# Performance work log

Hardware: AMD Instinct MI355X
Metric: run time of the kernel (lower is better)

## Reference

```python
"""Two-layer hybrid decoder trunk with parallel head groups (Hymba-style integration).

Each layer (sandwich-normalised, Gemma-2 style):
  a   = RMSNorm_pre_mix(x)
  z   = a @ w_in  -> columns split into [c_q | c_kv | k_rope | u_pool]
  A   = multi-head latent attention (DeepSeek-V3 style, causal) from c_q, c_kv, k_rope
  P   = multi-scale causal pooling mixer (PoolFormer style) from u_pool
  x   = x + RMSNorm_post_mix(concat([A, P]) @ w_out)
  x   = x + RMSNorm_post_ffn(SwiGLU(RMSNorm_pre_ffn(x)))

Inputs:  x (BATCH, SEQ, D_MODEL) float32, positions (BATCH, SEQ) int32, per-layer
         parameters stacked along a leading DEPTH axis.
Output:  (BATCH, SEQ, D_MODEL) residual stream after DEPTH layers.
"""
import jax, jax.numpy as jnp
from jax import lax

D_MODEL = 4096
BATCH = 2
SEQ = 8192
DEPTH = 2

N_HEADS = 16
QK_NOPE_DIM = 128
QK_ROPE_DIM = 64
V_HEAD_DIM = 128
Q_LORA_RANK = 896
KV_LORA_RANK = 512
MLA_WIDTH = N_HEADS * V_HEAD_DIM
ATTN_SCALE = (QK_NOPE_DIM + QK_ROPE_DIM) ** -0.5
ROPE_THETA = 10000.0
Q_BLOCK = 128

POOL_WINDOWS = (2, 4, 8, 16)
POOL_GROUPS = len(POOL_WINDOWS)
POOL_WIDTH = D_MODEL - MLA_WIDTH
POOL_GROUP_DIM = POOL_WIDTH // POOL_GROUPS

MIX_WIDTH = MLA_WIDTH + POOL_WIDTH
IN_DIM = Q_LORA_RANK + KV_LORA_RANK + QK_ROPE_DIM + POOL_WIDTH

D_FF = -(-8 * D_MODEL // (3 * 256)) * 256
NORM_EPS = 1e-6


def rmsnorm(x, g):
    xf = x.astype(jnp.float32)
    y = xf * lax.rsqrt(jnp.mean(xf * xf, axis=-1, keepdims=True) + NORM_EPS)
    return y.astype(x.dtype) * g


def rope_tables(positions, dtype):
    inv_freq = ROPE_THETA ** (-jnp.arange(0, QK_ROPE_DIM, 2, dtype=jnp.float32) / QK_ROPE_DIM)
    ang = positions.astype(jnp.float32)[..., None] * inv_freq
    return jnp.cos(ang).astype(dtype), jnp.sin(ang).astype(dtype)


def apply_rope(t, cos, sin):
    half = QK_ROPE_DIM // 2
    t1, t2 = t[..., :half], t[..., half:]
    return jnp.concatenate([t1 * cos - t2 * sin, t2 * cos + t1 * sin], axis=-1)


def causal_mla_attention(q_nope, q_rope, k_nope, k_rope, v):
    B, S, H, _ = q_nope.shape
    nb = S // Q_BLOCK
    k_idx = jnp.arange(S)

    def to_blocks(t):
        return t.reshape(B, nb, Q_BLOCK, *t.shape[2:]).swapaxes(0, 1)

    def block(args):
        qn, qr, start = args
        s = (jnp.einsum('bqhd,bkhd->bhqk', qn, k_nope, preferred_element_type=jnp.float32)
             + jnp.einsum('bqhr,bkr->bhqk', qr, k_rope, preferred_element_type=jnp.float32)) * ATTN_SCALE
        q_idx = start + jnp.arange(Q_BLOCK)
        mask = k_idx[None, :] <= q_idx[:, None]
        p = jax.nn.softmax(jnp.where(mask, s, -jnp.inf), axis=-1)
        return jnp.einsum('bhqk,bkhd->bqhd', p.astype(v.dtype), v)

    out = lax.map(block, (to_blocks(q_nope), to_blocks(q_rope), jnp.arange(nb) * Q_BLOCK))
    return out.swapaxes(0, 1).reshape(B, S, H, V_HEAD_DIM)


def multiscale_pool(u, pool_w, pool_scale):
    B, S, _ = u.shape
    groups = u.astype(jnp.float32).reshape(B, S, POOL_GROUPS, POOL_GROUP_DIM)
    cs = jnp.cumsum(groups, axis=1)
    t = jnp.arange(S)
    diffs = []
    for g, w in enumerate(POOL_WINDOWS):
        c = cs[:, :, g]
        lag = jnp.pad(c, ((0, 0), (w, 0), (0, 0)))[:, :S]
        cnt = jnp.minimum(t + 1, w).astype(jnp.float32)[None, :, None]
        diffs.append((c - lag) / cnt - groups[:, :, g])
    d = jnp.stack(diffs, axis=2).astype(u.dtype)
    y = jnp.einsum('bsgc,gcd->bsgd', d, pool_w).reshape(B, S, POOL_WIDTH)
    return y * pool_scale


def hybrid_mixer(a, cos, sin, w_in, q_norm, w_q_up, kv_norm, w_kv_up, pool_w, pool_scale, w_out):
    B, S, _ = a.shape
    z = a @ w_in
    o1 = Q_LORA_RANK
    o2 = o1 + KV_LORA_RANK
    o3 = o2 + QK_ROPE_DIM
    c_q, c_kv, k_rope, u = z[..., :o1], z[..., o1:o2], z[..., o2:o3], z[..., o3:]
    q = (rmsnorm(c_q, q_norm) @ w_q_up).reshape(B, S, N_HEADS, QK_NOPE_DIM + QK_ROPE_DIM)
    q_nope = q[..., :QK_NOPE_DIM]
    q_rope = apply_rope(q[..., QK_NOPE_DIM:], cos[:, :, None, :], sin[:, :, None, :])
    k_rope = apply_rope(k_rope, cos, sin)
    kv = (rmsnorm(c_kv, kv_norm) @ w_kv_up).reshape(B, S, N_HEADS, QK_NOPE_DIM + V_HEAD_DIM)
    k_nope, v = kv[..., :QK_NOPE_DIM], kv[..., QK_NOPE_DIM:]
    attn = causal_mla_attention(q_nope, q_rope, k_nope, k_rope, v).reshape(B, S, MLA_WIDTH)
    pool = multiscale_pool(u, pool_w, pool_scale)
    return jnp.concatenate([attn, pool], axis=-1) @ w_out


def swiglu(h, w_gate, w_up, w_down):
    return (jax.nn.silu(h @ w_gate) * (h @ w_up)) @ w_down


def setup_inputs(seed: int = 0) -> dict:
    key = jax.random.key(seed)
    ks = jax.random.split(key, 20)

    def w(k, shape, fan_in):
        return jax.random.normal(k, shape, jnp.float32) * fan_in ** -0.5

    def gain(k, shape):
        return 1.0 + 0.02 * jax.random.normal(k, shape, jnp.float32)

    x = jax.random.normal(ks[0], (BATCH, SEQ, D_MODEL), jnp.float32)
    offsets = jax.random.randint(ks[1], (BATCH, 1), 0, 1024, dtype=jnp.int32)
    positions = offsets + jnp.arange(SEQ, dtype=jnp.int32)[None, :]
    return {
        "x": x,
        "positions": positions,
        "w_in": w(ks[2], (DEPTH, D_MODEL, IN_DIM), D_MODEL),
        "q_norm": gain(ks[3], (DEPTH, Q_LORA_RANK)),
        "w_q_up": w(ks[4], (DEPTH, Q_LORA_RANK, N_HEADS * (QK_NOPE_DIM + QK_ROPE_DIM)), Q_LORA_RANK),
        "kv_norm": gain(ks[5], (DEPTH, KV_LORA_RANK)),
        "w_kv_up": w(ks[6], (DEPTH, KV_LORA_RANK, N_HEADS * (QK_NOPE_DIM + V_HEAD_DIM)), KV_LORA_RANK),
        "pool_w": w(ks[7], (DEPTH, POOL_GROUPS, POOL_GROUP_DIM, POOL_GROUP_DIM), POOL_GROUP_DIM),
        "pool_scale": gain(ks[8], (DEPTH, POOL_WIDTH)),
        "w_out": w(ks[9], (DEPTH, MIX_WIDTH, D_MODEL), MIX_WIDTH),
        "norm_pre_mix": gain(ks[10], (DEPTH, D_MODEL)),
        "norm_post_mix": gain(ks[11], (DEPTH, D_MODEL)),
        "norm_pre_ffn": gain(ks[12], (DEPTH, D_MODEL)),
        "norm_post_ffn": gain(ks[13], (DEPTH, D_MODEL)),
        "w_gate": w(ks[14], (DEPTH, D_MODEL, D_FF), D_MODEL),
        "w_up": w(ks[15], (DEPTH, D_MODEL, D_FF), D_MODEL),
        "w_down": w(ks[16], (DEPTH, D_FF, D_MODEL), D_FF),
    }


def reference(x, positions, w_in, q_norm, w_q_up, kv_norm, w_kv_up, pool_w, pool_scale, w_out,
              norm_pre_mix, norm_post_mix, norm_pre_ffn, norm_post_ffn, w_gate, w_up, w_down):
    cos, sin = rope_tables(positions, x.dtype)
    h = x
    for l in range(DEPTH):
        a = rmsnorm(h, norm_pre_mix[l])
        m = hybrid_mixer(a, cos, sin, w_in[l], q_norm[l], w_q_up[l], kv_norm[l], w_kv_up[l],
                         pool_w[l], pool_scale[l], w_out[l])
        h = h + rmsnorm(m, norm_post_mix[l])
        f = swiglu(rmsnorm(h, norm_pre_ffn[l]), w_gate[l], w_up[l], w_down[l])
        h = h + rmsnorm(f, norm_post_ffn[l])
    return h
```

## Files before the change

kernel.hip:

```cpp
#include <hip/hip_runtime.h>
#include <cstdio>
#include <cstdint>

constexpr int BATCH = 2, SEQ = 8192, M = BATCH * SEQ, DM = 4096, NH = 16;
constexpr int DNOPE = 128, DROPE = 64, DQK = 192, DV = 128;
constexpr int QLR = 896, KVLR = 512, IN_DIM = 3520, IN_PAD = 3584, POOLW = 2048, PGD = 512, DFF = 11008;
constexpr int QW = NH * DQK, KVW = NH * (DNOPE + DV);
constexpr int OQ = 0, OKV = QLR, OROPE = QLR + KVLR, OU = QLR + KVLR + DROPE;
constexpr float EPS = 1e-6f;
constexpr float QSCALE = 0.07216878364870322f * 1.4426950408889634f;

constexpr size_t MiB = 1u << 20;
constexpr size_t WS_CTL = 0, CTL_ZERO_BYTES = 64 * 1024;
constexpr size_t WS_RS = 512 * 1024;
constexpr size_t WS_ROPE = 1 * MiB;
constexpr size_t WS_W0 = 8 * MiB, W_LAYER = 330 * MiB;
constexpr size_t WO_IN = 0, WO_Q = 28 * MiB, WO_KV = 34 * MiB, WO_POOL = 38 * MiB, WO_OUT = 40 * MiB, WO_GU = 72 * MiB, WO_DN = 244 * MiB;
constexpr size_t WS_A = 668 * MiB;
constexpr size_t WS_MB = 796 * MiB;
constexpr size_t WS_ACT = 924 * MiB;
constexpr size_t WS_Z = 924 * MiB;
constexpr size_t WS_CQN = 1036 * MiB;
constexpr size_t WS_CKVN = 1064 * MiB;
constexpr size_t WS_KROPE = 1080 * MiB;
constexpr size_t WS_DP = 1082 * MiB;
constexpr size_t WS_Q = 1146 * MiB;
constexpr size_t WS_KIMG = 1268 * MiB;
constexpr size_t WS_VIMG = 1332 * MiB;
constexpr size_t WS_CAT = 1396 * MiB;
constexpr size_t WS_END = 1524 * MiB;
static_assert(WS_Q + (size_t)M * QW * 2 <= WS_ACT + (size_t)M * DFF * 2 && WS_ACT + (size_t)M * DFF * 2 <= WS_KIMG, "ws map");

constexpr int CW_TMO = 0, CW_BAR = 4096;

constexpr int RING_BYTES = 131072, LDSCTL_OFF = RING_BYTES, MISC_OFF = LDSCTL_OFF + 320, LDS_BYTES = 147456;
constexpr int NWAVES = 8;

#define GAS __attribute__((address_space(1)))
#define LAS __attribute__((address_space(3)))
typedef unsigned short bf16_t;
typedef unsigned v4u __attribute__((ext_vector_type(4)));
typedef unsigned v2u __attribute__((ext_vector_type(2)));
typedef float f32x4 __attribute__((ext_vector_type(4)));
typedef float f32x16 __attribute__((ext_vector_type(16)));
typedef short bf16x8 __attribute__((ext_vector_type(8)));
typedef short s16x4 __attribute__((ext_vector_type(4)));
#define LDS_WAIT() asm volatile("s_waitcnt lgkmcnt(0)" ::: "memory")

__device__ __forceinline__ unsigned cvt_pk_bf16(float lo, float hi) { unsigned r; asm volatile("v_cvt_pk_bf16_f32 %0, %1, %2" : "=v"(r) : "v"(lo), "v"(hi)); return r; }
__device__ __forceinline__ unsigned f2bf(float f) { unsigned u = __builtin_bit_cast(unsigned, f); return (u + 0x7fffu + ((u >> 16) & 1u)) >> 16; }
__device__ __forceinline__ unsigned pk2(float lo, float hi) { return f2bf(lo) | (f2bf(hi) << 16); }
__device__ __forceinline__ float bflo(unsigned w) { return __uint_as_float(w << 16); }
__device__ __forceinline__ float bfhi(unsigned w) { return __uint_as_float(w & 0xffff0000u); }
__device__ __forceinline__ float bf2f(unsigned short b) { return __uint_as_float(((unsigned)b) << 16); }
__device__ __forceinline__ float wave_sum(float v) {
#pragma unroll
    for (int o = 1; o < 64; o <<= 1) v += __shfl_xor(v, o);
    return v;
}

namespace pg8 {
#define PG8_LAS __attribute__((address_space(3)))
typedef unsigned u32x4 __attribute__((ext_vector_type(4)));
constexpr int BM = 256, BK = 64, HALF = 128, HTB = HALF * BK * 2, STAGE_BYTES = 8 * HTB, NXCD = 8, WGM = 8;

__host__ __device__ __forceinline__ int lds_byte(int r, int c) { const int st = (r >> 4) * 2 + (c >> 5), rr = r & 15, cc = c & 31, ob = rr * 64 + cc * 2; return st * 1024 + (ob ^ (((ob >> 9) & 1) << 5)); }
__host__ __device__ __forceinline__ void stage_rc(int b, int& R, int& C) { const int st = b / 1024, sb = b % 1024, swz = sb ^ (((sb >> 9) & 1) << 5); R = (st >> 1) * 16 + swz / 64; C = (st & 1) * 32 + (swz % 64) / 2; }
__host__ __device__ __forceinline__ int perm32(int rho) { const int n = rho >> 4, i = rho & 15; return 8 * (i >> 2) + 4 * n + (i & 3); }

struct Unit { int pm, pn; };
struct Gemm { const bf16_t* A; const bf16_t* Bt; int M, N, K, lda, agrp; };

struct StaticOrder {
    int nM, nN, nwg, G, c, wgm, rev = 0;
    __host__ __device__ void init(int M_, int N_, int G_, int c_, int wgm_ = WGM) { nM = M_ / BM; nN = N_ / BM; nwg = nM * nN; G = G_; c = c_; wgm = wgm_; }
    __host__ __device__ bool next(int i, Unit& u) const {
        const long L = (long)i * G + c; if (L >= nwg) return false;
        int wgid = (int)L; { const int q = nwg / NXCD, r = nwg % NXCD, xcd = wgid % NXCD, off = wgid / NXCD; wgid = (xcd < r ? xcd * (q + 1) : r * (q + 1) + (xcd - r) * q) + off; }
        const int nig = wgm * nN, gid = wgid / nig, fm = gid * wgm, gsz = (nM - fm) < wgm ? (nM - fm) : wgm;
        u.pm = fm + ((wgid % nig) % gsz); u.pn = (wgid % nig) / gsz; if (rev) u.pn = nN - 1 - u.pn; return true;
    }
};

__device__ __forceinline__ u32x4 pack8(const f32x4 a, const f32x4 b) { u32x4 w; w.x = cvt_pk_bf16(a[0], a[1]); w.y = cvt_pk_bf16(a[2], a[3]); w.z = cvt_pk_bf16(b[0], b[1]); w.w = cvt_pk_bf16(b[2], b[3]); return w; }

struct EpiStore {
    static constexpr bool PERM = true;
    bf16_t* O; int ldc; float scale; const float* rs;
    __device__ __forceinline__ void operator()(const f32x4 (&acc)[2][2][4][2], const Unit& u, int wr, int wc, int fr, int fq) const {
        const int row0 = u.pm * BM + wr * 64 + fr, col0 = u.pn * BM + wc * 32 + 8 * fq;
#pragma unroll
        for (int ai = 0; ai < 2; ++ai)
#pragma unroll
            for (int m = 0; m < 4; ++m) { const int row = row0 + ai * HALF + m * 16; bf16_t* rowp = O + (size_t)row * ldc + col0;
                const float s = rs ? scale * rs[row] : scale;
#pragma unroll
                for (int bj = 0; bj < 2; ++bj) *(u32x4*)(rowp + bj * HALF) = pack8(acc[ai][bj][m][0] * s, acc[ai][bj][m][1] * s); }
    }
};
struct EpiPool {
    static constexpr bool PERM = true;
    bf16_t* O; const float* ps;
    __device__ __forceinline__ void operator()(const f32x4 (&acc)[2][2][4][2], const Unit& u, int wr, int wc, int fr, int fq) const {
        const int row0 = u.pm * BM + wr * 64 + fr, col0 = u.pn * BM + wc * 32 + 8 * fq;
        f32x4 sv[2][2];
#pragma unroll
        for (int bj = 0; bj < 2; ++bj)
#pragma unroll
            for (int n = 0; n < 2; ++n) sv[bj][n] = *(const f32x4*)(ps + col0 + bj * HALF + 4 * n);
#pragma unroll
        for (int ai = 0; ai < 2; ++ai)
#pragma unroll
            for (int m = 0; m < 4; ++m) { bf16_t* rowp = O + (size_t)(row0 + ai * HALF + m * 16) * DM + POOLW + col0;
#pragma unroll
                for (int bj = 0; bj < 2; ++bj) *(u32x4*)(rowp + bj * HALF) = pack8(acc[ai][bj][m][0] * sv[bj][0], acc[ai][bj][m][1] * sv[bj][1]); }
    }
};
struct EpiKV {
    static constexpr bool PERM = true;
    unsigned char* kimg; unsigned char* vimg;
    __device__ __forceinline__ void operator()(const f32x4 (&acc)[2][2][4][2], const Unit& u, int wr, int wc, int fr, int fq) const {
        const int b = u.pm >> 5, pmm = u.pm & 31, h = u.pn;
#pragma unroll
        for (int ai = 0; ai < 2; ++ai)
#pragma unroll
            for (int m = 0; m < 4; ++m) {
                const int T = pmm * 4 + 2 * ai + wr, k = 16 * m + fr;
                const size_t tile = (size_t)((b * NH + h) * 128 + T) * 16384;
                *(u32x4*)(kimg + tile + (4 * wc + fq) * 1024 + k * 16) = pack8(acc[ai][0][m][0], acc[ai][0][m][1]);
                const int kk = k;
                *(u32x4*)(vimg + tile + ((kk >> 3) * 4 + wc) * 512 + ((kk & 7) * 32 + 8 * fq) * 2) = pack8(acc[ai][1][m][0], acc[ai][1][m][1]);
            }
    }
};
struct EpiSwiGLU {
    static constexpr bool PERM = true;
    bf16_t* O; const float* rs;
    __device__ __forceinline__ static float silu_mul(float g, float u) { const float e = __builtin_amdgcn_exp2f(g * -1.4426950408889634f); return g * __builtin_amdgcn_rcpf(1.0f + e) * u; }
    __device__ __forceinline__ void operator()(const f32x4 (&acc)[2][2][4][2], const Unit& u, int wr, int wc, int fr, int fq) const {
        const int row0 = u.pm * BM + wr * 64 + fr, col0 = u.pn * HALF + wc * 32 + 8 * fq;
#pragma unroll
        for (int ai = 0; ai < 2; ++ai)
#pragma unroll
            for (int m = 0; m < 4; ++m) { const int row = row0 + ai * HALF + m * 16; bf16_t* rowp = O + (size_t)row * DFF + col0;
                const float s = rs[row];
                f32x4 v0, v1;
#pragma unroll
                for (int j = 0; j < 4; ++j) { v0[j] = silu_mul(acc[ai][0][m][0][j] * s, acc[ai][1][m][0][j] * s); v1[j] = silu_mul(acc[ai][0][m][1][j] * s, acc[ai][1][m][1][j] * s); }
                *(u32x4*)rowp = pack8(v0, v1); }
    }
};

template <class Epi, bool ALIGN_EPI = true, bool SP2 = true>
__device__ __forceinline__ void gemm_phase(PG8_LAS unsigned char* lds, const Gemm g, const StaticOrder& S, const Epi& E) {
    int tid = threadIdx.x; asm volatile("" : "+v"(tid));
    const int wid = __builtin_amdgcn_readfirstlane(tid >> 6), lane = tid & 63, wr = wid >> 2, wc = wid & 3, fr = lane & 15, fq = lane >> 4;
    const int K = g.K, nt = K / BK, lda = g.lda;
    unsigned voffA[2], voffB[2];
#pragma unroll
    for (int i = 0; i < 2; ++i) { int R, C; stage_rc(tid * 16 + i * 8192, R, C); const int Rb = Epi::PERM ? ((R & ~31) + perm32(R & 31)) : R;
// ... 215 lines not shown
                                          const float* tab, bf16_t* O, LAS unsigned char* lds) {
    int tid = threadIdx.x; asm volatile("" : "+v"(tid));
    const int lane = tid & 63, l15 = lane & 15, g = lane >> 4; const int wid = __builtin_amdgcn_readfirstlane(tid >> 6);
    const int q0 = qb_ * 256; const long rowbase = (long)b * SEQ;
    const int NT = 4 * (qb_ + 1);
    const unsigned lds0 = (unsigned)(uintptr_t)lds;
    const unsigned char* kp = kimg + (size_t)((b * NH + h) * 128) * 16384 + (size_t)(2 * wid) * 1024 + lane * 16;
    const unsigned char* vp = vimg + (size_t)((b * NH + h) * 128) * 16384 + (size_t)(2 * wid) * 1024 + lane * 16;
    const unsigned char* rp = rimg + (size_t)(b * 128) * 8192 + (size_t)wid * 1024 + lane * 16;
#define DMA_TILE(T, slotoff) do { const unsigned d_ = (unsigned)__builtin_amdgcn_readfirstlane((int)(lds0 + (unsigned)(slotoff) + (unsigned)(2 * wid) * 1024u)); \
        const unsigned dr_ = (unsigned)__builtin_amdgcn_readfirstlane((int)(lds0 + (unsigned)(slotoff) + (unsigned)ROFF + (unsigned)wid * 1024u)); \
        const unsigned char* k_ = kp + (size_t)(T) * 16384; const unsigned char* v_ = vp + (size_t)(T) * 16384; \
        glds16(k_, d_); glds16(k_ + 1024, d_ + 1024u); glds16(rp + (size_t)(T) * 8192, dr_); glds16(v_, d_ + (unsigned)VOFF); glds16(v_ + 1024, d_ + (unsigned)VOFF + 1024u); } while (0)
    DMA_TILE(0, 0);
    bf16x8 qr[2][6];
#pragma unroll
    for (int qb = 0; qb < 2; ++qb) {
        const long qrow = rowbase + q0 + wid * 32 + 16 * qb + l15;
        const bf16_t* Qw = Q + qrow * QW + h * DQK;
#pragma unroll
        for (int ks = 0; ks < 6; ++ks) qr[qb][ks] = *(const bf16x8*)(Qw + ks * 32 + g * 8);
        const float* tr = tab + qrow * 64 + 8 * g;
        const f32x4 c0 = *(const f32x4*)(tr), c1 = *(const f32x4*)(tr + 4), s0 = *(const f32x4*)(tr + 32), s1 = *(const f32x4*)(tr + 36);
        const bf16x8 x1 = qr[qb][4], x2 = qr[qb][5];
        float o1[8], o2[8];
#pragma unroll
        for (int e = 0; e < 8; ++e) { const float a = bf2f((unsigned short)x1[e]), bb = bf2f((unsigned short)x2[e]); const float c = e < 4 ? c0[e & 3] : c1[e & 3], s = e < 4 ? s0[e & 3] : s1[e & 3];
            o1[e] = a * c - bb * s; o2[e] = bb * c + a * s; }
        v4u w1 = {cvt_pk(o1[0], o1[1]), cvt_pk(o1[2], o1[3]), cvt_pk(o1[4], o1[5]), cvt_pk(o1[6], o1[7])};
        v4u w2 = {cvt_pk(o2[0], o2[1]), cvt_pk(o2[2], o2[3]), cvt_pk(o2[4], o2[5]), cvt_pk(o2[6], o2[7])};
        qr[qb][4] = __builtin_bit_cast(bf16x8, w1); qr[qb][5] = __builtin_bit_cast(bf16x8, w2);
    }
#pragma unroll
    for (int qb = 0; qb < 2; ++qb)
#pragma unroll
        for (int ks = 0; ks < 6; ++ks) asm volatile("" : "+v"(qr[qb][ks]));
    float mref[2] = {0.f, 0.f}, l_reg[2] = {0.f, 0.f}; f32x4 o[8][2];
#pragma unroll
    for (int cb = 0; cb < 8; ++cb) { o[cb][0] = (f32x4){0.f, 0.f, 0.f, 0.f}; o[cb][1] = (f32x4){0.f, 0.f, 0.f, 0.f}; }
    f32x4 negm[2] = {(f32x4){0.f, 0.f, 0.f, 0.f}, (f32x4){0.f, 0.f, 0.f, 0.f}}; asm volatile("" : "+v"(negm[0]), "+v"(negm[1]));
    const int qrel0 = wid * 32 + l15;
    const lds_cptr kb0 = (lds_cptr)lds + g * 1024 + l15 * 16;
    const lds_cptr vb00 = (lds_cptr)lds + VOFF + (g >> 1) * 2048 + (g & 1) * 256 + (l15 >> 2) * 64 + (lane & 3) * 8;
    const bool young = wid >= 4;
    int sl = 0, sn = SLOTB;
    if (young) __builtin_amdgcn_s_setprio(1);
    ATT_WAIT_BAR(0);
    if (NT > 1) { DMA_TILE(1, sn); } sn = 2 * SLOTB;
#define ATT_STEP_BAR(t) do { ATT_WAIT_BAR(0); if ((t) + 2 < NT) { DMA_TILE((t) + 2, sn); } sn = (sn == (NSLOT - 1) * SLOTB) ? 0 : sn + SLOTB; } while (0)
#pragma unroll 1
    for (int t = 0; t < NT; ++t) {
        const bool live = !(t >= NT - 4 && 64 * (t - (NT - 4)) > 32 * wid + 31);
        if (live) {
            f32x4 s[4][2]; float alpha[2]; bf16x8 pa[2][2];
            qkt(s, kb0 + sl, qr, negm);
            const bool msk = t >= NT - 4 && 64 * (t - (NT - 4)) + 63 > 32 * wid;
            if (msk) cmask(s, t - (NT - 4), qrel0, g);
            bool redo = (t == 0);
            if (!redo) { redo = !softmax_fast(s, l_reg, pa);
                if (__builtin_expect(redo, 0)) { qkt(s, kb0 + sl, qr, negm); if (msk) cmask(s, t - (NT - 4), qrel0, g); } }
            if (__builtin_expect(redo, 0)) {
                softmax_exact(s, mref, negm, t == 0, l_reg, alpha, pa);
                if (__any(alpha[0] < 1.f || alpha[1] < 1.f)) {
#pragma unroll
                    for (int cb = 0; cb < 8; ++cb)
#pragma unroll
                        for (int r = 0; r < 4; ++r) { o[cb][0][r] *= alpha[0]; o[cb][1][r] *= alpha[1]; } } }
            SBAR();
            pv_tile(o, vb00 + sl, pa);
        }
        ATT_STEP_BAR(t);
        sl = (sl == (NSLOT - 1) * SLOTB) ? 0 : sl + SLOTB;
    }
#undef ATT_STEP_BAR
    if (young) __builtin_amdgcn_s_setprio(0);
#pragma unroll
    for (int qb = 0; qb < 2; ++qb) {
        float l = l_reg[qb]; l += __shfl_xor(l, 16); l += __shfl_xor(l, 32);
        const float rl = __builtin_amdgcn_rcpf(l);
        bf16_t* Ow = O + (size_t)(rowbase + q0 + wid * 32 + 16 * qb + l15) * DM + h * DV + 4 * g;
#pragma unroll
        for (int cb = 0; cb < 8; ++cb) { v2u w = {cvt_pk(o[cb][qb][0] * rl, o[cb][qb][1] * rl), cvt_pk(o[cb][qb][2] * rl, o[cb][qb][3] * rl)}; *(v2u*)(Ow + 16 * cb) = w; }
    }
#undef DMA_TILE
}
#undef SBAR
#undef ATT_WAIT_BAR
#undef MFMA16
}

#define XB_TMO      128
#define XB_XCNT(j)  (256  + 64 * (j))
#define XB_XSUB(j)  (1280 + 64 * (j))
#define XB_XGEN(j)  (2304 + 64 * (j))
#define XB_TOP      3328
#define XB_TOPGEN   3392
#define XCD_BAR_WORDS 3456
#define XB_SPIN_CAP (1u << 18)
__device__ __forceinline__ unsigned xb_ld(unsigned* p)              { return __hip_atomic_load(p, __ATOMIC_RELAXED, __HIP_MEMORY_SCOPE_AGENT); }
__device__ __forceinline__ unsigned xb_add(unsigned* p, unsigned v) { return __hip_atomic_fetch_add(p, v, __ATOMIC_RELAXED, __HIP_MEMORY_SCOPE_AGENT); }
__device__ __forceinline__ unsigned xb_xcc_id() { return (unsigned)__builtin_amdgcn_s_getreg((3 << 11) | 20) & 0xFu; }
#define XB_SPIN(cond, bar) do { unsigned _sp = 0; while (cond) { __builtin_amdgcn_s_sleep(1); \
    if ((++_sp & 255u) == 0u) { if (xb_ld(&(bar)[XB_TMO])) break; if (_sp > XB_SPIN_CAP) { atomicAdd(&(bar)[XB_TMO], 1u); break; } } } } while (0)
struct XcdBarrier { unsigned* bar; unsigned x; volatile LAS unsigned* st; };
__device__ __forceinline__ XcdBarrier xcd_barrier_post(unsigned* bar, volatile LAS unsigned* st) {
    XcdBarrier b; b.bar = bar; b.x = (unsigned)__builtin_amdgcn_readfirstlane((int)xb_xcc_id()); b.st = st;
    if (threadIdx.x == 0) (void)xb_add(&bar[XB_XCNT(b.x)], 1u);
    return b;
}
__device__ __forceinline__ void xcd_barrier_complete(unsigned* bar, unsigned x, unsigned& nloc, unsigned& nx) {
    const unsigned G = gridDim.x * gridDim.y * gridDim.z;
    unsigned sum, cnt, mine, sp = 0u;
    for (;;) {
        sum = 0u; cnt = 0u; mine = 0u;
#pragma unroll
        for (unsigned j = 0; j < 16; ++j) { const unsigned c = xb_ld(&bar[XB_XCNT(j)]); sum += c; cnt += (c > 0u) ? 1u : 0u; mine = (j == x) ? c : mine; }
        if (sum == G) break;
        __builtin_amdgcn_s_sleep(1);
        if ((++sp & 255u) == 0u) { if (xb_ld(&bar[XB_TMO])) break; if (sp > XB_SPIN_CAP) { atomicAdd(&bar[XB_TMO], 1u); break; } }
    }
    nloc = mine > 0u ? mine : 1u; nx = cnt > 0u ? cnt : 1u;
}
__device__ __forceinline__ void xcd_barrier(const XcdBarrier& b) {
    asm volatile("s_waitcnt vmcnt(0)" ::: "memory");
    __syncthreads();
    if (threadIdx.x == 0) {
        unsigned* bar = b.bar;
        __builtin_amdgcn_s_waitcnt(0);
        unsigned nloc = b.st[0], nx = b.st[1];
        if (nloc == 0u) { xcd_barrier_complete(bar, b.x, nloc, nx); b.st[0] = nloc; b.st[1] = nx; }
        const unsigned old = xb_add(&bar[XB_XSUB(b.x)], 1u);
        const unsigned gen = old / nloc;
        if (old + 1u == (gen + 1u) * nloc) {
            __builtin_amdgcn_fence(__ATOMIC_RELEASE, "agent");
            asm volatile("s_waitcnt vmcnt(0)" ::: "memory");
            const unsigned og = xb_add(&bar[XB_TOP], 1u);
            const unsigned tg = og / nx;
            if (og + 1u == (tg + 1u) * nx) xb_add(&bar[XB_TOPGEN], 1u);
            else XB_SPIN(xb_ld(&bar[XB_TOPGEN]) == tg, bar);
            __builtin_amdgcn_fence(__ATOMIC_ACQUIRE, "agent");
            xb_add(&bar[XB_XGEN(b.x)], 1u);
            asm volatile("s_waitcnt vmcnt(0)" ::: "memory");
        } else {
            XB_SPIN(xb_ld(&bar[XB_XGEN(b.x)]) == gen, bar);
            __builtin_amdgcn_fence(__ATOMIC_ACQUIRE, "agent");
            asm volatile("s_waitcnt vmcnt(0)" ::: "memory");
        }
    }
    __syncthreads();
}

__device__ __forceinline__ void group_barrier32(unsigned* cnt) {
    asm volatile("s_waitcnt vmcnt(0)" ::: "memory");
    __syncthreads();
    if (threadIdx.x == 0) {
        __builtin_amdgcn_fence(__ATOMIC_RELEASE, "agent");
        asm volatile("s_waitcnt vmcnt(0)" ::: "memory");
        const unsigned old = xb_add(cnt, 1u);
        const unsigned target = ((old >> 5) + 1u) << 5;
        unsigned sp = 0u; while (xb_ld(cnt) < target) { __builtin_amdgcn_s_sleep(1); if (++sp > (1u << 22)) break; }
        __builtin_amdgcn_fence(__ATOMIC_ACQUIRE, "agent");
        asm volatile("s_waitcnt vmcnt(0)" ::: "memory");
    }
    __syncthreads();
}

struct Ctx { int tid, lane, wave, gw, NGW, gtid, NT; LAS unsigned char* lds; };
__device__ __forceinline__ Ctx make_ctx(LAS unsigned char* lds) {
    Ctx C; int tid = threadIdx.x; asm volatile("" : "+v"(tid));
    C.tid = tid; C.lane = tid & 63; C.wave = __builtin_amdgcn_readfirstlane(tid >> 6);
    const int G = gridDim.x, bx = blockIdx.x; const int vcu = (G % 8 == 0) ? (bx % 8) * (G / 8) + bx / 8 : bx;
    C.gw = vcu * NWAVES + C.wave; C.NGW = G * NWAVES; C.gtid = vcu * (NWAVES * 64) + tid; C.NT = G * NWAVES * 64; C.lds = lds; return C;
}

__device__ __forceinline__ void transpose_item(const float* W, int ldw, int k0, int n0, bf16_t* WT, int ldk, int row_dst, LAS float* scr, int lane, const float* gain = nullptr) {
#pragma unroll 8
    for (int i = 0; i < 32; ++i) { const int kk = 2 * i + (lane >> 5); scr[kk * 33 + (lane & 31)] = W[(size_t)(k0 + kk) * ldw + n0 + (lane & 31)]; }
    const int c = lane & 7;
    f32x4 g0 = {1.f, 1.f, 1.f, 1.f}, g1 = g0;
    if (gain) { g0 = *(const GAS f32x4*)(gain + k0 + 8 * c); g1 = *(const GAS f32x4*)(gain + k0 + 8 * c + 4); }
    LDS_WAIT(); asm volatile("" ::: "memory");
#pragma unroll
    for (int j = 0; j < 4; ++j) { const int n = (lane >> 3) + 8 * j; const LAS float* s = scr + (8 * c) * 33 + n;
        v4u o; o.x = pk2(s[0 * 33] * g0.x, s[1 * 33] * g0.y); o.y = pk2(s[2 * 33] * g0.z, s[3 * 33] * g0.w); o.z = pk2(s[4 * 33] * g1.x, s[5 * 33] * g1.y); o.w = pk2(s[6 * 33] * g1.z, s[7 * 33] * g1.w);
        *(GAS v4u*)(WT + (size_t)(row_dst + n) * ldk + k0 + 8 * c) = o; }
    LDS_WAIT(); asm volatile("" ::: "memory");
}
struct WSrc { const float *w_in, *w_q, *w_kv, *pool_w, *w_out, *w_gate, *w_up, *w_down, *g_mix, *g_ffn; };
__device__ __forceinline__ void convert_weights(LAS unsigned char* lds_, const WSrc& S, unsigned char* wl) {
    const Ctx C = make_ctx(lds_);
    LAS float* scr = (LAS float*)(C.lds + C.wave * 16384);
    constexpr int I_IN = (DM / 64) * (IN_DIM / 32), I_Q = (QLR / 64) * (QW / 32), I_KV = (KVLR / 64) * (KVW / 32), I_P = 4 * (PGD / 64) * (PGD / 32), I_O = (DM / 64) * (DM / 32),
                  I_G = (DM / 64) * (DFF / 32), I_D = (DFF / 64) * (DM / 32);
    constexpr int NITEMS = I_IN + I_Q + I_KV + I_P + I_O + 2 * I_G + I_D;
    bf16_t* t_in = (bf16_t*)(wl + WO_IN); bf16_t* t_q = (bf16_t*)(wl + WO_Q); bf16_t* t_kv = (bf16_t*)(wl + WO_KV); bf16_t* t_p = (bf16_t*)(wl + WO_POOL);
    bf16_t* t_o = (bf16_t*)(wl + WO_OUT); bf16_t* t_gu = (bf16_t*)(wl + WO_GU); bf16_t* t_dn = (bf16_t*)(wl + WO_DN);
    for (int it = C.gw; it < NITEMS; it += C.NGW) {
        int r = it;
        if (r < I_IN) { const int nb = IN_DIM / 32, kb = r / nb, n0 = (r % nb) * 32; transpose_item(S.w_in, IN_DIM, kb * 64, n0, t_in, DM, n0, scr, C.lane, S.g_mix); continue; } r -= I_IN;
        if (r < I_Q) { const int nb = QW / 32, kb = r / nb, n0 = (r % nb) * 32; transpose_item(S.w_q, QW, kb * 64, n0, t_q, QLR, n0, scr, C.lane); continue; } r -= I_Q;
        if (r < I_KV) { const int nb = KVW / 32, kb = r / nb, n0 = (r % nb) * 32; transpose_item(S.w_kv, KVW, kb * 64, n0, t_kv, KVLR, n0, scr, C.lane); continue; } r -= I_KV;
        if (r < I_P) { const int per = (PGD / 64) * (PGD / 32), gi = r / per, rr = r % per, nb = PGD / 32, kb = rr / nb, n0 = (rr % nb) * 32;
            transpose_item(S.pool_w + (size_t)gi * PGD * PGD, PGD, kb * 64, n0, t_p, PGD, gi * PGD + n0, scr, C.lane); continue; } r -= I_P;
        if (r < I_O) { const int nb = DM / 32, kb = r / nb, n0 = (r % nb) * 32; transpose_item(S.w_out, DM, kb * 64, n0, t_o, DM, n0, scr, C.lane); continue; } r -= I_O;
        if (r < I_G) { const int nb = DFF / 32, kb = r / nb, n0 = (r % nb) * 32; transpose_item(S.w_gate, DFF, kb * 64, n0, t_gu, DM, 256 * (n0 >> 7) + (n0 & 127), scr, C.lane, S.g_ffn); continue; } r -= I_G;
        if (r < I_G) { const int nb = DFF / 32, kb = r / nb, n0 = (r % nb) * 32; transpose_item(S.w_up, DFF, kb * 64, n0, t_gu, DM, 256 * (n0 >> 7) + 128 + (n0 & 127), scr, C.lane, S.g_ffn); continue; } r -= I_G;
        { const int nb = DM / 32, kb = r / nb, n0 = (r % nb) * 32; transpose_item(S.w_down, DM, kb * 64, n0, t_dn, DFF, n0, scr, C.lane); }
    }
    { v4u* p = (v4u*)(t_in + (size_t)IN_DIM * DM); const int n16 = (IN_PAD - IN_DIM) * DM * 2 / 16; for (int i = C.gtid; i < n16; i += C.NT) p[i] = (v4u){0u, 0u, 0u, 0u}; }
}
__device__ __forceinline__ void rope_table(LAS unsigned char* lds_, const int* pos, float* tab) {
    const Ctx C = make_ctx(lds_);
    for (int it = C.gtid; it < M * 32; it += C.NT) { const int m = it >> 5, i = it & 31;
        const float inv = powf(10000.0f, -(float)(2 * i) / 64.0f); const float ang = (float)pos[m] * inv;
        float s, c; sincosf(ang, &s, &c); tab[(size_t)m * 64 + i] = c; tab[(size_t)m * 64 + 32 + i] = s; }
}
__device__ __forceinline__ void xcopy_first(LAS unsigned char* lds_, const float* x, bf16_t* hb, float* rs) {
    const Ctx C = make_ctx(lds_);
    for (int m = C.gw; m < M; m += C.NGW) {
        const GAS f32x4* xr = (const GAS f32x4*)(x + (size_t)m * DM) + C.lane;
        f32x4 v[16]; float ss = 0.f;
#pragma unroll
        for (int j = 0; j < 16; ++j) { v[j] = xr[64 * j]; ss += (v[j].x * v[j].x + v[j].y * v[j].y) + (v[j].z * v[j].z + v[j].w * v[j].w); }
        ss = wave_sum(ss);
        if (C.lane == 0) rs[m] = rsqrtf(ss * (1.f / DM) + EPS);
        GAS v2u* o8 = (GAS v2u*)(hb + (size_t)m * DM) + C.lane;
#pragma unroll
        for (int j = 0; j < 16; ++j) { v2u w; w.x = pk2(v[j].x, v[j].y); w.y = pk2(v[j].z, v[j].w); o8[64 * j] = w; }
    }
}
template <bool HIN_F32, bool OUT_F32>
__device__ __forceinline__ void resnorm(LAS unsigned char* lds_, const bf16_t* mb, const void* hin_, const float* gpost, bf16_t* hb_out, float* outf, float* rs) {
    const Ctx C = make_ctx(lds_);
    for (int m = C.gw; m < M; m += C.NGW) {
        const GAS v4u* mr = (const GAS v4u*)(mb + (size_t)m * DM) + C.lane;
        v4u mw[8]; float ss = 0.f;
#pragma unroll
        for (int j = 0; j < 8; ++j) { mw[j] = mr[64 * j];
#pragma unroll
            for (int e = 0; e < 4; ++e) { const float lo = bflo(mw[j][e]), hi = bfhi(mw[j][e]); ss += lo * lo + hi * hi; } }
        const float rstd = rsqrtf(wave_sum(ss) * (1.f / DM) + EPS);
        float s2 = 0.f;
#pragma unroll
        for (int j = 0; j < 8; ++j) {
            const size_t col = (size_t)8 * (C.lane + 64 * j);
// ... 67 lines not shown
            const int bb = m >> 13, sq = m & (SEQ - 1), T = sq >> 6, k = sq & 63;
            *(bf16_t*)(rimg + (size_t)(bb * 128 + T) * 8192 + (d >> 3) * 1024 + k * 16 + (d & 7) * 2) = (bf16_t)f2bf(r);
        }
    }
    for (int it = C.gtid; it < (M / 4) * 256; it += C.NT) {
        const int rb = it >> 8, ch = it & 255, g = ch >> 6, r0 = 4 * rb, sq0 = r0 & (SEQ - 1);
        const bf16_t* up0 = z + (size_t)r0 * IN_PAD + OU + ch * 8; bf16_t* dp0 = dp + (size_t)r0 * POOLW + ch * 8;
        if (g == 0) pool_block<2>(up0, sq0, dp0); else if (g == 1) pool_block<4>(up0, sq0, dp0); else if (g == 2) pool_block<8>(up0, sq0, dp0); else pool_block<16>(up0, sq0, dp0);
    }
}

#ifndef ATT_REP
#define ATT_REP 1
#endif
#ifdef NO_THIN
#define THIN_CALL if (0)
#else
#define THIN_CALL
#endif
#ifdef NO_GEMM
#define GEMM_CALL if (0)
#else
#define GEMM_CALL
#endif
struct Args { const float* in[17]; float* out; unsigned char* ws; };
typedef const __attribute__((address_space(4))) Args* KArgs;
__device__ __forceinline__ KArgs kargs() { KArgs p = (KArgs)__builtin_amdgcn_kernarg_segment_ptr(); asm volatile("" : "+s"(p)); return p; }
#define KIN(k) ((const float*)kargs()->in[k])
__global__ void __launch_bounds__(NWAVES * 64, 2) fwd_kernel(Args args) {
    extern __shared__ __attribute__((aligned(16))) unsigned char lds_raw[];
    LAS unsigned char* lds = (LAS unsigned char*)lds_raw;
    const int G = gridDim.x, bx = blockIdx.x; const int vcu = (G % 8 == 0) ? (bx % 8) * (G / 8) + bx / 8 : bx;
    unsigned char* ws = kargs()->ws;
    unsigned* ctl = (unsigned*)(ws + WS_CTL);
    for (int u = threadIdx.x; u < (LDS_BYTES - LDSCTL_OFF) / 4; u += NWAVES * 64) ((LAS unsigned*)(lds + LDSCTL_OFF))[u] = 0u;
    __syncthreads();
    volatile LAS unsigned* MISC = (volatile LAS unsigned*)(lds + MISC_OFF);
    (void)xcd_barrier_post(ctl + CW_BAR, MISC + 8);

#define WSP(off) (kargs()->ws + (off))
#define GRID_BARRIER() do { XcdBarrier b_; b_.bar = (unsigned*)WSP(WS_CTL) + CW_BAR; b_.x = (unsigned)__builtin_amdgcn_readfirstlane((int)xb_xcc_id()); \
        b_.st = (volatile LAS unsigned*)(lds + MISC_OFF) + 8; xcd_barrier(b_); } while (0)
#define tab  ((float*)WSP(WS_ROPE))
#define RS   ((float*)WSP(WS_RS))
#define A    ((bf16_t*)WSP(WS_A))
#define MB   ((bf16_t*)WSP(WS_MB))
#define ACT  ((bf16_t*)WSP(WS_ACT))
#define Z    ((bf16_t*)WSP(WS_Z))
#define CQN  ((bf16_t*)WSP(WS_CQN))
#define CKVN ((bf16_t*)WSP(WS_CKVN))
#define RIMG (WSP(WS_KROPE))
#define DP   ((bf16_t*)WSP(WS_DP))
#define Q    ((bf16_t*)WSP(WS_Q))
#define KIMG (WSP(WS_KIMG))
#define VIMG (WSP(WS_VIMG))
#define CAT  ((bf16_t*)WSP(WS_CAT))
#pragma unroll 1
    for (int l = 0; l < 2; ++l) {
        WSrc S; S.w_in = KIN(2) + (size_t)l * DM * IN_DIM; S.w_q = KIN(4) + (size_t)l * QLR * QW; S.w_kv = KIN(6) + (size_t)l * KVLR * KVW; S.pool_w = KIN(7) + (size_t)l * 4 * PGD * PGD;
        S.w_out = KIN(9) + (size_t)l * DM * DM; S.w_gate = KIN(14) + (size_t)l * DM * DFF; S.w_up = KIN(15) + (size_t)l * DM * DFF; S.w_down = KIN(16) + (size_t)l * DFF * DM; S.g_mix = KIN(10) + (size_t)l * DM; S.g_ffn = KIN(12) + (size_t)l * DM;
        THIN_CALL convert_weights(lds, S, WSP(WS_W0) + (size_t)l * W_LAYER);
    }
    THIN_CALL rope_table(lds, (const int*)KIN(1), tab);
    THIN_CALL xcopy_first(lds, KIN(0), A, RS);
    GRID_BARRIER();

#pragma unroll 1
    for (int l = 0; l < 2; ++l) {
#define wl (WSP(WS_W0) + (size_t)l * W_LAYER)
        { pg8::Gemm g{A, (const bf16_t*)(wl + WO_IN), M, IN_PAD, DM, DM, 0}; pg8::StaticOrder S; S.init(M, IN_PAD, G, bx);
          pg8::EpiStore E{Z, IN_PAD, 1.0f, RS}; GEMM_CALL pg8::gemm_phase<pg8::EpiStore>(lds, g, S, E); }
        GRID_BARRIER();
        THIN_CALL mixer_prep(lds, Z, KIN(3) + (size_t)l * QLR, KIN(5) + (size_t)l * KVLR, tab, CQN, CKVN, RIMG, DP);
        GRID_BARRIER();
        { pg8::Gemm g{DP, (const bf16_t*)(wl + WO_POOL), M, POOLW, PGD, POOLW, PGD}; pg8::StaticOrder S; S.init(M, POOLW, G, bx);
          pg8::EpiPool E{CAT, KIN(8) + (size_t)l * POOLW}; GEMM_CALL pg8::gemm_phase<pg8::EpiPool>(lds, g, S, E); }
        { pg8::Gemm g{CQN, (const bf16_t*)(wl + WO_Q), M, QW, QLR, QLR, 0}; pg8::StaticOrder S; S.init(M, QW, G, bx);
          pg8::EpiStore E{Q, QW, QSCALE, nullptr}; GEMM_CALL pg8::gemm_phase<pg8::EpiStore>(lds, g, S, E); }
        { pg8::Gemm g{CKVN, (const bf16_t*)(wl + WO_KV), M, KVW, KVLR, KVLR, 0}; pg8::StaticOrder S; S.init(M, KVW, G, bx);
          pg8::EpiKV E{KIMG, VIMG}; GEMM_CALL pg8::gemm_phase<pg8::EpiKV>(lds, g, S, E); }
        GRID_BARRIER();
#ifndef NO_ATT
        {
            if (G == 256) { const int s = vcu & 7, bh = vcu >> 3;
#pragma unroll 1
                for (int i = 0; i < 4 * ATT_REP; ++i) { const int qb = ((i & 3) == 0) ? 31 - s : ((i & 3) == 1) ? 16 + s : ((i & 3) == 2) ? 15 - s : s;
                    att::attn_unit(bh >> 4, bh & 15, qb, Q, KIMG, VIMG, RIMG, tab, CAT, lds); } }
            else {
#pragma unroll 1
                for (int L = bx; L < BATCH * NH * 32; L += G) { const int bh = L >> 5, qb = 31 - (L & 31); att::attn_unit(bh >> 4, bh & 15, qb, Q, KIMG, VIMG, RIMG, tab, CAT, lds); } }
        }
#endif
        GRID_BARRIER();
        { pg8::Gemm g{CAT, (const bf16_t*)(wl + WO_OUT), M, DM, DM, DM, 0}; pg8::StaticOrder S; S.init(M, DM, G, bx);
          pg8::EpiStore E{MB, DM, 1.0f, nullptr}; GEMM_CALL pg8::gemm_phase<pg8::EpiStore>(lds, g, S, E); }
        GRID_BARRIER();
        if (l == 0) { THIN_CALL resnorm<true, false>(lds, MB, KIN(0), KIN(11), A, nullptr, RS); }
        else { THIN_CALL resnorm<false, false>(lds, MB, A, KIN(11) + DM, A, nullptr, RS); }
        GRID_BARRIER();
        { pg8::Gemm g{A, (const bf16_t*)(wl + WO_GU), M, 2 * DFF, DM, DM, 0}; pg8::StaticOrder S; S.init(M, 2 * DFF, G, bx); S.rev = 1;
          pg8::EpiSwiGLU E{ACT, RS}; GEMM_CALL pg8::gemm_phase<pg8::EpiSwiGLU>(lds, g, S, E); }
        if (G == 256) group_barrier32((unsigned*)WSP(WS_CTL) + 8192 + 64 * (blockIdx.x & 7)); else GRID_BARRIER();
        { pg8::Gemm g{ACT, (const bf16_t*)(wl + WO_DN), M, DM, DFF, DFF, 0}; pg8::StaticOrder S; S.init(M, DM, G, bx, 4);
          pg8::EpiStore E{MB, DM, 1.0f, nullptr}; GEMM_CALL pg8::gemm_phase<pg8::EpiStore>(lds, g, S, E); }
        GRID_BARRIER();
        if (l == 0) { THIN_CALL resnorm<false, false>(lds, MB, A, KIN(13), A, nullptr, RS); }
        else { THIN_CALL resnorm<false, true>(lds, MB, A, KIN(13) + DM, nullptr, kargs()->out, nullptr); }
        if (l == 0) GRID_BARRIER();
    }
}

#undef WSP
#undef tab
#undef RS
#undef A
#undef MB
#undef ACT
#undef Z
#undef CQN
#undef CKVN
#undef RIMG
#undef DP
#undef Q
#undef KIMG
#undef VIMG
#undef CAT
#undef wl
extern "C" void kernel_launch(void* const* d_in, const int* in_sizes, int n_in, void* d_out, int out_size, void* d_ws, size_t ws_size, hipStream_t stream) {
    static int grid = 0;
    if (grid == 0) {
        if (n_in != 17 || out_size != M * DM || ws_size < WS_END) { fprintf(stderr, "kernel_launch: unexpected shapes (n_in %d, out %d, ws %zu; need ws >= %zu)\n", n_in, out_size, ws_size, (size_t)WS_END); grid = -1; return; }
        int dev = 0, cus = 0, per_cu = 0;
        if (hipGetDevice(&dev) != hipSuccess || hipDeviceGetAttribute(&cus, hipDeviceAttributeMultiprocessorCount, dev) != hipSuccess) { grid = -1; return; }
        if (hipFuncSetAttribute((const void*)fwd_kernel, hipFuncAttributeMaxDynamicSharedMemorySize, LDS_BYTES) != hipSuccess) { fprintf(stderr, "kernel_launch: hipFuncSetAttribute failed\n"); grid = -1; return; }
        if (hipOccupancyMaxActiveBlocksPerMultiprocessor(&per_cu, (const void*)fwd_kernel, NWAVES * 64, LDS_BYTES) != hipSuccess || per_cu < 1)
            fprintf(stderr, "kernel_launch: note: occupancy query reports %d workgroups per CU\n", per_cu);
        (void)hipGetLastError();
        grid = cus;
    }
    if (grid < 0) return;
    (void)in_sizes;
    if (hipMemsetAsync((char*)d_ws + WS_CTL, 0, CTL_ZERO_BYTES, stream) != hipSuccess) return;
    Args a{};
    for (int i = 0; i < 17; ++i) a.in[i] = (const float*)d_in[i];
    a.out = (float*)d_out; a.ws = (unsigned char*)d_ws;
    hipLaunchKernelGGL(fwd_kernel, dim3(grid), dim3(NWAVES * 64), LDS_BYTES, stream, a);
    const hipError_t le = hipPeekAtLastError();
    if (le != hipSuccess) fprintf(stderr, "kernel_launch: launch failed: %s\n", hipGetErrorName(le));
}
```

Baseline: 11.09 ms.

## Remap down-proj tiles per XCD pair and regroup attention units by head

Adds a 'pair' tile ordering for the down-projection GEMM that gives each XCD a fixed 4x8 tile block region, so each XCD reuses its own A rows and B columns in its L2. The 32-block group barrier between the SwiGLU and down-proj GEMMs becomes a full grid barrier. Attention work is reassigned so each CU handles one head across both batches with paired causal q-blocks (s, 31-s), and a trailing LDS wait plus barrier is added after each attention unit. The aim is better cache locality and load balance, at the cost of a heavier barrier before the down-projection.

```diff
diff --git a/kernel.hip b/kernel.hip
--- a/kernel.hip
+++ b/kernel.hip
@@ -72,10 +72,13 @@
 struct Gemm { const bf16_t* A; const bf16_t* Bt; int M, N, K, lda, agrp; };
 
 struct StaticOrder {
-    int nM, nN, nwg, G, c, wgm, rev = 0;
+    int nM, nN, nwg, G, c, wgm, rev = 0, pair = 0;
     __host__ __device__ void init(int M_, int N_, int G_, int c_, int wgm_ = WGM) { nM = M_ / BM; nN = N_ / BM; nwg = nM * nN; G = G_; c = c_; wgm = wgm_; }
     __host__ __device__ bool next(int i, Unit& u) const {
         const long L = (long)i * G + c; if (L >= nwg) return false;
+        if (pair) {
+            const int xcd = (int)(L % NXCD), off = (int)(L / NXCD), gid = off >> 5, w = off & 31;
+            u.pm = 16 * (xcd >> 1) + 4 * gid + (w & 3); u.pn = 8 * (xcd & 1) + (w >> 2); return true; }
         int wgid = (int)L; { const int q = nwg / NXCD, r = nwg % NXCD, xcd = wgid % NXCD, off = wgid / NXCD; wgid = (xcd < r ? xcd * (q + 1) : r * (q + 1) + (xcd - r) * q) + off; }
         const int nig = wgm * nN, gid = wgid / nig, fm = gid * wgm, gsz = (nM - fm) < wgm ? (nM - fm) : wgm;
         u.pm = fm + ((wgid % nig) % gsz); u.pn = (wgid % nig) / gsz; if (rev) u.pn = nN - 1 - u.pn; return true;
@@ -457,6 +460,7 @@
 #pragma unroll
         for (int cb = 0; cb < 8; ++cb) { v2u w = {cvt_pk(o[cb][qb][0] * rl, o[cb][qb][1] * rl), cvt_pk(o[cb][qb][2] * rl, o[cb][qb][3] * rl)}; *(v2u*)(Ow + 16 * cb) = w; }
     }
+    asm volatile("s_waitcnt lgkmcnt(0)\n\ts_barrier" ::: "memory");
 #undef DMA_TILE
 }
 #undef SBAR
@@ -521,21 +525,6 @@
             __builtin_amdgcn_fence(__ATOMIC_ACQUIRE, "agent");
             asm volatile("s_waitcnt vmcnt(0)" ::: "memory");
         }
-    }
-    __syncthreads();
-}
-
-__device__ __forceinline__ void group_barrier32(unsigned* cnt) {
-    asm volatile("s_waitcnt vmcnt(0)" ::: "memory");
-    __syncthreads();
-    if (threadIdx.x == 0) {
-        __builtin_amdgcn_fence(__ATOMIC_RELEASE, "agent");
-        asm volatile("s_waitcnt vmcnt(0)" ::: "memory");
-        const unsigned old = xb_add(cnt, 1u);
-        const unsigned target = ((old >> 5) + 1u) << 5;
-        unsigned sp = 0u; while (xb_ld(cnt) < target) { __builtin_amdgcn_s_sleep(1); if (++sp > (1u << 22)) break; }
-        __builtin_amdgcn_fence(__ATOMIC_ACQUIRE, "agent");
-        asm volatile("s_waitcnt vmcnt(0)" ::: "memory");
     }
     __syncthreads();
 }
@@ -769,10 +758,10 @@
         GRID_BARRIER();
 #ifndef NO_ATT
         {
-            if (G == 256) { const int s = vcu & 7, bh = vcu >> 3;
+            if (G == 256) { const int s = vcu & 15, h = vcu >> 4;
 #pragma unroll 1
-                for (int i = 0; i < 4 * ATT_REP; ++i) { const int qb = ((i & 3) == 0) ? 31 - s : ((i & 3) == 1) ? 16 + s : ((i & 3) == 2) ? 15 - s : s;
-                    att::attn_unit(bh >> 4, bh & 15, qb, Q, KIMG, VIMG, RIMG, tab, CAT, lds); } }
+                for (int i = 0; i < 4 * ATT_REP; ++i) { const int qb = (i & 1) ? s : 31 - s;
+                    att::attn_unit((i >> 1) & 1, h, qb, Q, KIMG, VIMG, RIMG, tab, CAT, lds); } }
             else {
 #pragma unroll 1
                 for (int L = bx; L < BATCH * NH * 32; L += G) { const int bh = L >> 5, qb = 31 - (L & 31); att::attn_unit(bh >> 4, bh & 15, qb, Q, KIMG, VIMG, RIMG, tab, CAT, lds); } }
@@ -787,8 +776,8 @@
         GRID_BARRIER();
         { pg8::Gemm g{A, (const bf16_t*)(wl + WO_GU), M, 2 * DFF, DM, DM, 0}; pg8::StaticOrder S; S.init(M, 2 * DFF, G, bx); S.rev = 1;
           pg8::EpiSwiGLU E{ACT, RS}; GEMM_CALL pg8::gemm_phase<pg8::EpiSwiGLU>(lds, g, S, E); }
-        if (G == 256) group_barrier32((unsigned*)WSP(WS_CTL) + 8192 + 64 * (blockIdx.x & 7)); else GRID_BARRIER();
-        { pg8::Gemm g{ACT, (const bf16_t*)(wl + WO_DN), M, DM, DFF, DFF, 0}; pg8::StaticOrder S; S.init(M, DM, G, bx, 4);
+        GRID_BARRIER();
+        { pg8::Gemm g{ACT, (const bf16_t*)(wl + WO_DN), M, DM, DFF, DFF, 0}; pg8::StaticOrder S; S.init(M, DM, G, bx, 4); S.pair = (G == 256) ? 1 : 0;
           pg8::EpiStore E{MB, DM, 1.0f, nullptr}; GEMM_CALL pg8::gemm_phase<pg8::EpiStore>(lds, g, S, E); }
         GRID_BARRIER();
         if (l == 0) { THIN_CALL resnorm<false, false>(lds, MB, A, KIN(13), A, nullptr, RS); }
```

Result: no change. 11.06 ms (median of 2 runs) (-0.3%).
